# Kernel tuning notes

Hardware: AMD Instinct MI355X
Metric: run time of the kernel (lower is better)

Reference implementation:

```python
import math
import jax, jax.numpy as jnp
from jax import lax
import numpy as np

D_MODEL = 1024
BATCH = 32
SEQ = 256
DEPTH = 2
DEC_BATCH = 2
DEC_SEQ = 4096

F32 = jnp.float32
GRID_W = 64
POS_BASE = 10000.0
N_DIR = 2
N_EVEN = (DEPTH + 1) // 2
N_ODD = DEPTH // 2
N_MOD = 6
CHUNK = 64
SHORT_CONV = 3
NORM_EPS = 1e-6

A_HEAD_DIM = 128
A_WIDTH = D_MODEL // 2
A_HEADS = A_WIDTH // A_HEAD_DIM
A_FGATE_LO = 3.0
A_FGATE_HI = 6.0
A_COLS = (A_WIDTH, A_WIDTH, A_WIDTH, A_WIDTH, 2 * N_DIR * A_HEADS)
A_IN = sum(A_COLS)

B_HEAD_DIM = 64
B_WIDTH = D_MODEL // 2
B_HEADS = B_WIDTH // B_HEAD_DIM
B_DECAY_RANK = 64
B_AAA_RANK = 64
B_GATE_RANK = 128
B_DECAY_SCALE = 0.606531
B_W0_LO = -6.5
B_W0_HI = -1.5
B_LN_EPS = 64e-5
B_COLS = (B_WIDTH, B_WIDTH, B_WIDTH, N_DIR * B_DECAY_RANK, B_AAA_RANK, B_GATE_RANK)
B_IN = sum(B_COLS)
EVEN_IN = A_IN + B_IN

C_INNER = 2 * D_MODEL
C_HEAD_DIM = 64
C_HEADS = C_INNER // C_HEAD_DIM
C_GROUPS = 8
C_STATE = 128
C_BC = C_GROUPS * C_STATE
C_XBC = C_INNER + 2 * C_BC
ODD_COLS = (C_INNER, C_XBC, N_DIR * C_HEADS)
ODD_IN = sum(ODD_COLS)

FFN_HIDDEN = ((8 * D_MODEL + 3 * 256 - 1) // (3 * 256)) * 256


def split_last(x, sizes):
    return jnp.split(x, np.cumsum(sizes)[:-1].tolist(), axis=-1)


def rev(z, axis, backward):
    return jnp.flip(z, axis) if backward else z


def rms_norm(x, w):
    xf = x.astype(F32)
    y = xf * lax.rsqrt(jnp.mean(xf * xf, -1, keepdims=True) + NORM_EPS) * w.astype(F32)
    return y.astype(x.dtype)


def head_norm(x, w, b, eps):
    xf = x.astype(F32)
    xc = xf - jnp.mean(xf, -1, keepdims=True)
    y = xc * lax.rsqrt(jnp.mean(xc * xc, -1, keepdims=True) + eps) * w.astype(F32)
    return y if b is None else y + b.astype(F32)


def centred_dwconv(x, w, b):
    pad = w.shape[0] // 2
    y = lax.conv_general_dilated(x, w[:, None, :].astype(x.dtype), window_strides=(1,), padding=[(pad, pad)],
                                 dimension_numbers=('NWC', 'WIO', 'NWC'), feature_group_count=x.shape[-1])
    return y + b


def centred_shift(p, mu):
    prev = jnp.pad(p, ((0, 0), (1, 0), (0, 0)))[:, :-1]
    nxt = jnp.pad(p, ((0, 0), (0, 1), (0, 0)))[:, 1:]
    return p + mu * (0.5 * (prev + nxt) - p)


def to_heads(z, nh):
    b, t, w = z.shape
    return z.reshape(b, t, nh, w // nh).transpose(0, 2, 1, 3)


def grid_pos_embed(rows, dim):
    r = jnp.repeat(jnp.arange(rows, dtype=F32), GRID_W)
    col = jnp.tile(jnp.arange(GRID_W, dtype=F32), rows)
    nf = dim // 4
    freq = jnp.exp(-math.log(POS_BASE) * jnp.arange(nf, dtype=F32) / nf)
    ar, ac = r[:, None] * freq, col[:, None] * freq
    return jnp.concatenate([jnp.sin(ar), jnp.cos(ar), jnp.sin(ac), jnp.cos(ac)], -1)


def modulation(cvec, w, b):
    m = jax.nn.silu(cvec) @ w + b
    return [z[:, None, :] for z in jnp.split(m, N_MOD, axis=-1)]


def swiglu(h, w_in, w_out):
    gate, up = jnp.split(h @ w_in, 2, axis=-1)
    return (jax.nn.silu(gate) * up) @ w_out


def mlstm_chunkwise(q, k, v, log_i, log_f, c0, n0, m0):
    bsz, nh, t, dh = q.shape
    nc = t // CHUNK
    qc, kc, vc = (z.reshape(bsz, nh, nc, CHUNK, dh) for z in (q, k, v))
    li = log_i.reshape(bsz, nh, nc, CHUNK)
    b = jnp.cumsum(log_f.reshape(bsz, nh, nc, CHUNK), axis=-1)
    b_end = b[..., -1]
    e = b_end[..., None] - b + li
    m_loc = jnp.max(e, -1)
    w_loc = jnp.exp(e - m_loc[..., None])
    c_loc = jnp.einsum('bhcs,bhcsk,bhcsv->bhckv', w_loc, kc, vc)
    n_loc = jnp.einsum('bhcs,bhcsk->bhck', w_loc, kc)

    def step(carry, inp):
        c, n, m = carry
        be, ml, cl, nl = inp
        m_new = jnp.maximum(be + m, ml)
        dec, sc = jnp.exp(be + m - m_new), jnp.exp(ml - m_new)
        c_new = dec[..., None, None] * c + sc[..., None, None] * cl
        n_new = dec[..., None] * n + sc[..., None] * nl
        return (c_new, n_new, m_new), (c, n, m)

    xs = tuple(jnp.moveaxis(z, 2, 0) for z in (b_end, m_loc, c_loc, n_loc))
    (cf, nf, mf), (cs, ns, ms) = lax.scan(step, (c0, n0, m0), xs)
    cs, ns, ms = jnp.moveaxis(cs, 0, 2), jnp.moveaxis(ns, 0, 2), jnp.moveaxis(ms, 0, 2)
    g = b + ms[..., None]
    causal = jnp.tril(jnp.ones((CHUNK, CHUNK), bool))
    d = jnp.where(causal, b[..., :, None] - b[..., None, :] + li[..., None, :], -jnp.inf)
    m_out = jnp.maximum(g, jnp.max(d, -1))
    w_intra = jnp.exp(d - m_out[..., None])
    w_inter = jnp.exp(g - m_out)
    s = jnp.einsum('bhctk,bhcsk->bhcts', qc, kc) * w_intra
    num = jnp.einsum('bhcts,bhcsv->bhctv', s, vc) + w_inter[..., None] * jnp.einsum('bhctk,bhckv->bhctv', qc, cs)
    den = jnp.sum(s, -1) + w_inter * jnp.einsum('bhctk,bhck->bhct', qc, ns)
    h = num / jnp.maximum(jnp.abs(den), jnp.exp(-m_out))[..., None]
    return h.reshape(bsz, nh, t, dh), (cf, nf, mf)


def rwkv7_scan(r, decay, k, v, kk, a, s0):
    def step(s, inp):
        r_t, w_t, k_t, v_t, kk_t, a_t = inp
        s_kk = jnp.einsum('bhvk,bhk->bhv', s, kk_t)
        s = (s * w_t[:, :, None, :] - s_kk[..., :, None] * (kk_t * a_t)[:, :, None, :]
             + v_t[..., :, None] * k_t[:, :, None, :])
        return s, jnp.einsum('bhvk,bhk->bhv', s, r_t)

    xs = tuple(jnp.moveaxis(z, 1, 0) for z in (r, decay, k, v, kk, a))
    s_final, y = lax.scan(step, s0, xs)
    return jnp.moveaxis(y, 0, 1), s_final


def ssd_chunkwise(x, dt, a, bm, cm, s0):
    bsz, t, nh, hp = x.shape
    ng, nst = bm.shape[2], bm.shape[3]
    hr = nh // ng
    nc = t // CHUNK
    xc = x.reshape(bsz, nc, CHUNK, ng, hr, hp)
    dtc = dt.reshape(bsz, nc, CHUNK, ng, hr)
    bc = bm.reshape(bsz, nc, CHUNK, ng, nst)
    cc = cm.reshape(bsz, nc, CHUNK, ng, nst)
    cum = jnp.cumsum(dtc * a.reshape(ng, hr), axis=2)
    causal = jnp.tril(jnp.ones((CHUNK, CHUNK), bool))[:, :, None, None]
    seg = jnp.exp(jnp.where(causal, cum[:, :, :, None] - cum[:, :, None, :], -jnp.inf))
    dx = dtc[..., None] * xc
    cb = jnp.einsum('bctgn,bcsgn->bctsg', cc, bc)
    y_diag = jnp.einsum('bctsg,bctsgr,bcsgrp->bctgrp', cb, seg, dx)
    decay_end = jnp.exp(cum[:, :, -1:] - cum)
    s_loc = jnp.einsum('bclgn,bclgr,bclgrp->bcgrpn', bc, decay_end, dx)
    chunk_decay = jnp.exp(cum[:, :, -1])

    def step(s, inp):
        cd, sl = inp
        return cd[..., None, None] * s + sl, s

    s_fin, s_start = lax.scan(step, s0.reshape(bsz, ng, hr, hp, nst),
                              (jnp.moveaxis(chunk_decay, 1, 0), jnp.moveaxis(s_loc, 1, 0)))
    s_start = jnp.moveaxis(s_start, 0, 1)
    y_off = jnp.einsum('bctgn,bcgrpn,bctgr->bctgrp', cc, s_start, jnp.exp(cum))
    y = (y_diag + y_off).reshape(bsz, t, nh, hp)
    return y, s_fin.reshape(bsz, nh, hp, nst)


def even_mixer(h, init_state, w_in, a_conv_w, a_conv_b, a_gate_b, a_norm_w,
               b_mu, b_w0, b_w_up, b_a0, b_a_up, b_g_up, b_k_k, b_k_a, b_u, b_ln_w, b_ln_b, w_out):
    c0, n0, m0, s0 = init_state
    bsz, t, _ = h.shape
    proj = h @ w_in
    pa, pb = proj[..., :A_IN], proj[..., A_IN:]
    aq, ak, av, ao, agate = split_last(pa, A_COLS)
    qk = jax.nn.silu(centred_dwconv(jnp.concatenate([aq, ak], -1), a_conv_w, a_conv_b))
    aq, ak = jnp.split(qk.astype(F32), 2, axis=-1)
    q = to_heads(aq, A_HEADS)
    k = to_heads(ak, A_HEADS) * (A_HEAD_DIM ** -0.5)
    v = to_heads(av.astype(F32), A_HEADS)
    gates = (agate.reshape(bsz, t, 2, N_DIR, A_HEADS) + a_gate_b).astype(F32)
    log_i = jnp.moveaxis(gates[:, :, 0], 1, -1)
    log_f = jax.nn.log_sigmoid(jnp.moveaxis(gates[:, :, 1], 1, -1))
    ha = jnp.zeros_like(q)
    st_a = []
    for d in range(N_DIR):
        bw = d == 1
        hd, st = mlstm_chunkwise(rev(q, 2, bw), rev(k, 2, bw), rev(v, 2, bw), rev(log_i[:, d], 2, bw),
                                 rev(log_f[:, d], 2, bw), c0[:, d], n0[:, d], m0[:, d])
        ha = ha + rev(hd, 2, bw)
        st_a.append(st)
    ha = head_norm(ha, a_norm_w.reshape(A_HEADS, 1, A_HEAD_DIM), None, NORM_EPS)
    ya = ha.transpose(0, 2, 1, 3).reshape(bsz, t, A_WIDTH).astype(h.dtype) * jax.nn.sigmoid(ao)
    pb = centred_shift(pb, b_mu).astype(F32)
    br, bk, bv, bw_lo, ba_lo, bg_lo = split_last(pb, B_COLS)
    a = jax.nn.sigmoid(b_a0.astype(F32) + ba_lo @ b_a_up.astype(F32))
    g = jax.nn.sigmoid(bg_lo) @ b_g_up.astype(F32)
    kk = (bk * b_k_k).reshape(bsz, t, B_HEADS, B_HEAD_DIM)
    kk = kk / jnp.maximum(jnp.sqrt(jnp.sum(kk * kk, -1, keepdims=True)), 1e-12)
    kb = bk * (1.0 + (a - 1.0) * b_k_a)
    shp = (bsz, t, B_HEADS, B_HEAD_DIM)
    r, kb, vb, ah = br.reshape(shp), kb.reshape(shp), bv.reshape(shp), a.reshape(shp)
    yb = jnp.zeros_like(r)
    bonus = jnp.zeros_like(r)
    st_b = []
    for d, w_lo in enumerate(jnp.split(bw_lo, N_DIR, axis=-1)):
        bw = d == 1
        decay = jnp.exp(-B_DECAY_SCALE * jax.nn.sigmoid(b_w0[d] + jnp.tanh(w_lo) @ b_w_up[d].astype(F32))).reshape(shp)
        yd, sd = rwkv7_scan(*(rev(z, 1, bw) for z in (r, decay, kb, vb, kk, ah)), s0[:, d])
# ... rest of the reference not shown
```

## Files before the change

### kernel.hip

```cpp
#include <hip/hip_runtime.h>
#include <stdint.h>

typedef unsigned short bf16_t;
#define DEV __device__ __forceinline__

constexpr int M_ROWS = 16384;
constexpr int FFN_H = 2816;

DEV float bf2f(bf16_t v) { return __uint_as_float(((unsigned)v) << 16); }
DEV bf16_t f2bf(float f) { unsigned u = __float_as_uint(f); return (bf16_t)((u + 0x7fffu + ((u >> 16) & 1u)) >> 16); }
DEV float sigmoidf_(float x) { return __builtin_amdgcn_rcpf(1.f + __expf(-x)); }
DEV float siluf_(float x) { return x * __builtin_amdgcn_rcpf(1.f + __expf(-x)); }
DEV float logsigmoidf_(float x) { return fminf(x, 0.f) - log1pf(__expf(-fabsf(x))); }
DEV float softplusf_(float x) { return fmaxf(x, 0.f) + log1pf(__expf(-fabsf(x))); }
DEV float wave_sum(float v) {
#pragma unroll
    for (int o = 32; o > 0; o >>= 1) v += __shfl_xor(v, o);
    return v;
}
DEV float block_sum_256(float v, float* sm) {
    v = wave_sum(v);
    if ((threadIdx.x & 63) == 0) sm[threadIdx.x >> 6] = v;
    __syncthreads();
    float r = sm[0] + sm[1] + sm[2] + sm[3];
// ... 155 lines not shown
                            for (int m = 0; m < 4; ++m) { rp[m] = dpp_prev(acc[ai][bj][m][n][e]); rn[m] = dpp_next(acc[ai][bj][m][n][e]); }
#pragma unroll
                            for (int m = 0; m < 4; ++m) {
                                const float pv = f0 ? (m == 0 ? te[n][e] : rp[m == 0 ? 0 : m - 1]) : rp[m];
                                const float nv = f15 ? (m == 3 ? be[n][e] : rn[m == 3 ? 3 : m + 1]) : rn[m];
                                const float c = acc[ai][bj][m][n][e];
                                o[m][e] = c + w0[e] * (0.5f * (pv + nv) - c);
                            }
                        }
#pragma unroll
                        for (int m = 0; m < 4; ++m) { ow[m][n].x = cvt_pk_bf16(o[m][0], o[m][1]); ow[m][n].y = cvt_pk_bf16(o[m][2], o[m][3]); }
                    }
                }
#pragma unroll
                for (int m = 0; m < 4; ++m) {
                    const size_t row = (size_t)(row0 + ai * HALF + m * 16);
                    u32x4 w; w.x = ow[m][0].x; w.y = ow[m][0].y; w.z = ow[m][1].x; w.w = ow[m][1].y;
                    *(u32x4*)(O + row * ldo + c8) = w;
                    if (side && c8 >= side_lo && c8 < side_lo + side_n) { float* sp = side + row * side_n + (c8 - side_lo); *(f32x4*)sp = acc[ai][bj][m][0]; *(f32x4*)(sp + 4) = acc[ai][bj][m][1]; }
                }
            }
    }
};
__device__ __forceinline__ void store16_wt(void* p, u32x4 v) { asm volatile("global_store_dwordx4 %0, %1, off sc1\n\ts_nop 1" :: "v"(p), "v"(v) : "memory"); }
struct EpiSwiGLU {
    static constexpr bool PERM = true, AFTER_DRAIN = false;
    bf16_t* ACT; int ldo; bool wt;
    __device__ __forceinline__ void operator()(const f32x4 (&acc)[2][2][4][2], const Unit& u, int wr, int wc, int fr, int fq) const {
        const int row0 = u.pm * BM + wr * 64 + fr, col0 = u.pn * HALF + wc * 32 + 8 * fq;
#pragma unroll
        for (int ai = 0; ai < 2; ++ai)
#pragma unroll
            for (int m = 0; m < 4; ++m) {
                const size_t row = (size_t)(row0 + ai * HALF + m * 16);
                float o[8];
#pragma unroll
                for (int n = 0; n < 2; ++n)
#pragma unroll
                    for (int e = 0; e < 4; ++e) o[n * 4 + e] = pg_silu(acc[ai][0][m][n][e]) * acc[ai][1][m][n][e];
                u32x4 w; w.x = cvt_pk_bf16(o[0], o[1]); w.y = cvt_pk_bf16(o[2], o[3]); w.z = cvt_pk_bf16(o[4], o[5]); w.w = cvt_pk_bf16(o[6], o[7]);
                if (wt) store16_wt(ACT + row * ldo + col0, w); else *(u32x4*)(ACT + row * ldo + col0) = w;
            }
    }
};
struct EpiResid {
    static constexpr bool PERM = false, AFTER_DRAIN = false;
    float* X; const float* gate; const float* rowss; float rs_inv_n;
    __device__ __forceinline__ void operator()(const f32x4 (&acc)[2][2][4][2], const Unit& u, int wr, int wc, int fr, int fq) const {
        const int row0 = u.pm * BM + wr * 64 + fr, col0 = u.pn * BM + wc * 32 + 4 * fq;
        const float* g = gate + row_cls(u.pm * BM) * 6144;
        f32x4 gv[2][2];
#pragma unroll
        for (int bj = 0; bj < 2; ++bj)
#pragma unroll
            for (int n = 0; n < 2; ++n) gv[bj][n] = *(const f32x4*)(g + col0 + bj * HALF + n * 16);
#pragma unroll
        for (int ai = 0; ai < 2; ++ai)
#pragma unroll
            for (int m = 0; m < 4; ++m) {
                const size_t row = (size_t)(row0 + ai * HALF + m * 16);
                const float rs = rowss ? rsqrtf(rowss[row] * rs_inv_n + 1e-6f) : 1.f;
                float* xp = X + row * 1024 + col0;
#pragma unroll
                for (int bj = 0; bj < 2; ++bj)
#pragma unroll
                    for (int n = 0; n < 2; ++n) {
                        f32x4 x = *(const f32x4*)(xp + bj * HALF + n * 16);
                        x += gv[bj][n] * (acc[ai][bj][m][n] * rs);
                        *(f32x4*)(xp + bj * HALF + n * 16) = x;
                    }
            }
    }
};
struct EpiResidNorm {
    static constexpr bool PERM = true, AFTER_DRAIN = true;
    bf16_t* XB; float* OUT; const float* gate; const float* rowss; float rs_inv_n;
    float* RS; unsigned* cnt; unsigned* tmo;
    const float* nw; const float* mods; int sh_idx, sc_idx; bf16_t* H;
    unsigned* done;
    __device__ __forceinline__ void operator()(const f32x4 (&)[2][2][4][2], const Unit&, int, int, int, int) const {}
    __device__ __forceinline__ void fused(f32x4 (&acc)[2][2][4][2], const Unit& u, int wr, int wc, int fr, int fq, PG8_LAS unsigned char*, int, int) const {
        const int row0 = u.pm * BM + wr * 64 + fr, col0 = u.pn * BM + wc * 32 + 8 * fq;
        const int cls = row_cls(u.pm * BM);
        {
            const float* g = gate + cls * 6144;
            f32x4 gv[2][2];
#pragma unroll
            for (int bj = 0; bj < 2; ++bj)
#pragma unroll
                for (int n = 0; n < 2; ++n) gv[bj][n] = *(const f32x4*)(g + col0 + bj * HALF + n * 4);
            u32x4 xb[2][2]; float rsb[2];
            const float* rsrc = rowss ? rowss : RS;
#define ERN_LOAD(g_, slot_) do { const size_t row_ = (size_t)(row0 + ((g_) >> 2) * HALF + ((g_) & 3) * 16); const bf16_t* xp_ = XB + row_ * 1024 + col0; \
                _Pragma("unroll") for (int bj_ = 0; bj_ < 2; ++bj_) xb[slot_][bj_] = *(const u32x4*)(xp_ + bj_ * HALF); \
                rsb[slot_] = rsrc[row_]; } while (0)
            ERN_LOAD(0, 0);
// ... 63 lines not shown
        for (int bj = 0; bj < 2; ++bj) {
            const int c = col0 + bj * HALF;
#pragma unroll
            for (int ai = 0; ai < 2; ++ai)
#pragma unroll
                for (int m = 0; m < 4; ++m) {
                    const f32x4 o0 = acc[ai][bj][m][0] * rstd[ai][m] * wv[bj][0] + sv[bj][0], o1 = acc[ai][bj][m][1] * rstd[ai][m] * wv[bj][1] + sv[bj][1];
                    const size_t off = (size_t)(row0 + ai * HALF + m * 16) * 1024 + c;
                    if (mods) { u32x4 w; w.x = cvt_pk_bf16(o0[0], o0[1]); w.y = cvt_pk_bf16(o0[2], o0[3]); w.z = cvt_pk_bf16(o1[0], o1[1]); w.w = cvt_pk_bf16(o1[2], o1[3]); if (done) store16_wt(H + off, w); else *(u32x4*)(H + off) = w; }
                    else { *(f32x4*)(OUT + off) = o0; *(f32x4*)(OUT + off + 4) = o1; }
                }
        }
        if (done) {
            asm volatile("s_waitcnt vmcnt(0)" ::: "memory");
            __syncthreads();
            if (threadIdx.x == 0) (void)__hip_atomic_fetch_add(done + u.pm, 1u, __ATOMIC_RELAXED, __HIP_MEMORY_SCOPE_AGENT);
        }
        if (!mods && threadIdx.x == 0 && __hip_atomic_load(tmo, __ATOMIC_RELAXED, __HIP_MEMORY_SCOPE_AGENT) != 0u) OUT[(size_t)(u.pm * BM) * 1024 + u.pn * BM] = __builtin_nanf("");
    }
};
struct EpiGateZ {
    static constexpr bool PERM = true, AFTER_DRAIN = false;
    const bf16_t* YS; bf16_t* Y2; int ld; float* rowss;
    const bf16_t* YS2;
    __device__ __forceinline__ void operator()(const f32x4 (&acc)[2][2][4][2], const Unit& u, int wr, int wc, int fr, int fq) const {
        const int row0 = u.pm * BM + wr * 64 + fr, col0 = u.pn * BM + wc * 32 + 8 * fq;
        u32x4 yb[2][2], yc[2][2];
        const bool latt = u.pm >= 32; const float latw = latt ? 1.f : 0.f;
#define EGZ_LOAD(g_, slot_) do { const size_t row_ = (size_t)(row0 + ((g_) >> 2) * HALF + ((g_) & 3) * 16); \
            _Pragma("unroll") for (int bj_ = 0; bj_ < 2; ++bj_) { const int cgl_ = col0 + bj_ * HALF; \
                const size_t sl_ = (size_t)(((cgl_ >> 5) & 1) * 32 + (cgl_ >> 6)); const bf16_t* p1_ = YS + (sl_ * 16384 + row_) * 32 + (cgl_ & 31); \
                yb[slot_][bj_] = *(const u32x4*)p1_; yc[slot_][bj_] = *(const u32x4*)(latt ? YS2 + (sl_ * 8192 + (row_ - 8192)) * 32 + (cgl_ & 31) : p1_); } } while (0)
        EGZ_LOAD(0, 0);
#pragma unroll
        for (int g = 0; g < 8; ++g) {
            const int ai = g >> 2, m = g & 3, sl = g & 1;
            if (g < 7) EGZ_LOAD(g + 1, sl ^ 1);
            const size_t row = (size_t)(row0 + ai * HALF + m * 16);
            float ss = 0.f;
#pragma unroll
            for (int bj = 0; bj < 2; ++bj) {
                const size_t po = row * ld + col0 + bj * HALF;
                const u32x4 y = yb[sl][bj], y2 = yc[sl][bj];
                const unsigned yy[4] = {y.x, y.y, y.z, y.w}, yz[4] = {y2.x, y2.y, y2.z, y2.w};
                float o[8];
#pragma unroll
                for (int e = 0; e < 8; ++e) {
                    const float ys = __uint_as_float((e & 1) ? (yy[e >> 1] & 0xffff0000u) : (yy[e >> 1] << 16)) + latw * __uint_as_float((e & 1) ? (yz[e >> 1] & 0xffff0000u) : (yz[e >> 1] << 16));
                    const float z = acc[ai][bj][m][e >> 2][e & 3];
// ... 120 lines not shown
    }
    PG8_WAIT_V(0);
    if constexpr (!ALIGN_EPI) { if (wr == 0) PG8_BAR; }
    PG8_BAR;
    if constexpr (Epi::AFTER_DRAIN) { E.fused(acc, cur, wr, wc, fr, fq, lds, wid, lane); S.done(cur); }
#undef PG8_SA
#undef PG8_SB
#undef PG8_STAGE
#undef PG8_LDA
#undef PG8_LDB
#undef PG8_MMA
#undef PG8_WAIT_V
#undef PG8_WAIT_L
#undef PG8_BAR
#undef PG8_SCHED
}
}


struct ConvJob { const float* W; const float* kscale; bf16_t* WT; int ldw, K, Ndst, mode, c0, nvalid, item0, nitems; };
constexpr int MAX_CONV = 6;
struct ConvArgs { ConvJob j[MAX_CONV]; int njobs, total, pad0, pad1; };

DEV void conv_item(const ConvJob& J, int item, float* scr, int lane, bool wt = false) {
    const int nblk = J.Ndst / 32, kb = item / nblk, nb = item % nblk, k0 = 64 * kb, n0 = 32 * nb;
    int sc0, nv;
    if (J.mode == 0) { sc0 = J.c0 + n0; nv = J.nvalid - n0; } else { sc0 = ((n0 >> 7) & 1) * 2816 + (n0 >> 8) * 128 + (n0 & 127); nv = 32; }
    const int cc = lane & 31;
    const bool ok = cc < nv;
    const float* src = J.W + (size_t)(k0 + (lane >> 5)) * J.ldw + sc0 + (ok ? cc : 0);
    float v[32];
#pragma unroll
    for (int i = 0; i < 32; ++i) v[i] = src[(size_t)(2 * i) * J.ldw];
    if (J.kscale) {
#pragma unroll
        for (int i = 0; i < 32; ++i) v[i] *= J.kscale[k0 + 2 * i + (lane >> 5)];
    }
#pragma unroll
    for (int i = 0; i < 32; ++i) scr[(2 * i + (lane >> 5)) * 33 + cc] = ok ? v[i] : 0.f;
    asm volatile("s_waitcnt lgkmcnt(0)" ::: "memory");
    const int c = lane & 7;
#pragma unroll
    for (int j = 0; j < 4; ++j) {
        const int n = (lane >> 3) + 8 * j;
        const float* s = scr + (8 * c) * 33 + n;
        uint4 o;
        o.x = pg8::cvt_pk_bf16(s[0 * 33], s[1 * 33]); o.y = pg8::cvt_pk_bf16(s[2 * 33], s[3 * 33]);
        o.z = pg8::cvt_pk_bf16(s[4 * 33], s[5 * 33]); o.w = pg8::cvt_pk_bf16(s[6 * 33], s[7 * 33]);
        if (wt) { pg8::u32x4 ow; ow.x = o.x; ow.y = o.y; ow.z = o.z; ow.w = o.w; pg8::store16_wt(J.WT + (size_t)(n0 + n) * J.K + k0 + 8 * c, ow); }
        else *(uint4*)(J.WT + (size_t)(n0 + n) * J.K + k0 + 8 * c) = o;
    }
    asm volatile("s_waitcnt lgkmcnt(0)" ::: "memory");
}
DEV void conv_all(const ConvArgs& a, float* scr_wave, int gw, int ngw, int lane, bool wt = false) {
    for (int it = gw; it < a.total; it += ngw) {
#pragma unroll
        for (int ji = 0; ji < MAX_CONV; ++ji)
            if (ji < a.njobs && it >= a.j[ji].item0 && it < a.j[ji].item0 + a.j[ji].nitems) conv_item(a.j[ji], it - a.j[ji].item0, scr_wave, lane, wt);
    }
}

DEV uint2 pack4_bf16(float a, float b, float c, float d) { uint2 r; r.x = pg8::cvt_pk_bf16(a, b); r.y = pg8::cvt_pk_bf16(c, d); return r; }

DEV void unpack8(const uint4 raw, float (&f)[8]) {
    f[0] = __uint_as_float(raw.x << 16); f[1] = __uint_as_float(raw.x & 0xffff0000u);
    f[2] = __uint_as_float(raw.y << 16); f[3] = __uint_as_float(raw.y & 0xffff0000u);
    f[4] = __uint_as_float(raw.z << 16); f[5] = __uint_as_float(raw.z & 0xffff0000u);
    f[6] = __uint_as_float(raw.w << 16); f[7] = __uint_as_float(raw.w & 0xffff0000u);
}
DEV uint4 pack8(const float (&f)[8]) {
    uint4 w; w.x = pg8::cvt_pk_bf16(f[0], f[1]); w.y = pg8::cvt_pk_bf16(f[2], f[3]); w.z = pg8::cvt_pk_bf16(f[4], f[5]); w.w = pg8::cvt_pk_bf16(f[6], f[7]); return w;
}


DEV bf16_t* had_slab(bf16_t* A, bf16_t* B, int slab) { return slab < 28 ? A + (size_t)slab * M_ROWS * 32 : B + (size_t)(slab - 28) * M_ROWS * 32; }
DEV const bf16_t* had_slab(const bf16_t* A, const bf16_t* B, int slab) { return slab < 28 ? A + (size_t)slab * M_ROWS * 32 : B + (size_t)(slab - 28) * M_ROWS * 32; }
DEV void phase_embed(const float* xp, const float* xs, float* X, int gw, int ngw, int lane) {
    for (int row = gw; row < M_ROWS; row += ngw) {
        const float* src = row < 8192 ? xp + (size_t)row * 1024 : xs + (size_t)(row - 8192) * 1024;
        const int t = (row - 8192) & 4095;
#pragma unroll
// ... 1300 lines not shown
        __builtin_amdgcn_s_sleep(1);
        if ((++sp & 255u) == 0u) { if (xb_ld(&bar[XB_TMO])) break; if (sp > XB_SPIN_CAP) { atomicAdd(&bar[XB_TMO], 1u); break; } }
    }
    nloc = mine > 0u ? mine : 1u; nx = cnt > 0u ? cnt : 1u;
}
__device__ __forceinline__ void xcd_barrier(const XcdBarrier& b) {
    asm volatile("s_waitcnt vmcnt(0)" ::: "memory");
    __syncthreads();
    if (threadIdx.x == 0) {
        unsigned* bar = b.bar;
        __builtin_amdgcn_s_waitcnt(0);
        unsigned nloc = b.st[0], nx = b.st[1];
        if (nloc == 0u) { xcd_barrier_complete(bar, b.x, nloc, nx); b.st[0] = nloc; b.st[1] = nx; }
        const unsigned old = xb_add(&bar[XB_XSUB(b.x)], 1u);
        const unsigned gen = old / nloc;
        if (old + 1u == (gen + 1u) * nloc) {
            __builtin_amdgcn_fence(__ATOMIC_RELEASE, "agent");
            asm volatile("s_waitcnt vmcnt(0)" ::: "memory");
            const unsigned og = xb_add(&bar[XB_TOP], 1u);
            const unsigned tg = og / nx;
            if (og + 1u == (tg + 1u) * nx) xb_add(&bar[XB_TOPGEN], 1u);
            else XB_SPIN(xb_ld(&bar[XB_TOPGEN]) == tg, bar);
            __builtin_amdgcn_fence(__ATOMIC_ACQUIRE, "agent");
            xb_add(&bar[XB_XGEN(b.x)], 1u);
            asm volatile("s_waitcnt vmcnt(0)" ::: "memory");
        } else {
            XB_SPIN(xb_ld(&bar[XB_XGEN(b.x)]) == gen, bar);
            __builtin_amdgcn_fence(__ATOMIC_ACQUIRE, "agent");
            asm volatile("s_waitcnt vmcnt(0)" ::: "memory");
        }
    }
    __syncthreads();
}

constexpr int LDS_BYTES = 163840;
constexpr int LDS_MISC = 163328;
struct MegaArgs { const float* in[40]; float* out; unsigned char* ws; ConvArgs ca, cb, cc, cd, ce; };

__global__ void __launch_bounds__(512, 2) mega_fwd(MegaArgs a) {
    extern __shared__ __attribute__((aligned(16))) unsigned char lds[];
    const int G = (int)gridDim.x, blk = (int)blockIdx.x, ngw = G * 8;
    if (G != 256) { if (threadIdx.x == 0) a.out[(size_t)blk * 1024] = __builtin_nanf(""); return; }
#define TIDX() int tid = threadIdx.x; asm volatile("" : "+v"(tid)); const int lane = tid & 63, wave = __builtin_amdgcn_readfirstlane(tid >> 6), gw = blk * 8 + wave; (void)lane; (void)gw
    { TIDX(); for (int u = tid; u < (LDS_BYTES - LDS_MISC) / 4; u += 512) ((unsigned*)(lds + LDS_MISC))[u] = 0u; }
    __syncthreads();
    unsigned char* ws = a.ws;
    const size_t MiB = 1u << 20;
    XcdBarrier bar = xcd_barrier_post((unsigned*)ws, (volatile LAS unsigned*)(lds + LDS_MISC));
#define GRID_BAR() xcd_barrier(bar)
#define PANEL_WAIT(ctr) do { if (threadIdx.x == 0) { unsigned* c_ = (ctr) + (8 * (blk & 7) + ((blk >> 3) & 7));     \
        XB_SPIN(xb_ld(c_) < 4u, bar.bar); __builtin_amdgcn_fence(__ATOMIC_ACQUIRE, "agent"); asm volatile("s_waitcnt vmcnt(0)" ::: "memory"); } __syncthreads(); } while (0)

    const float* x_prompt = a.in[0]; const float* x_sample = a.in[1];
    const float* st_c = a.in[2]; const float* st_n = a.in[3]; const float* st_m = a.in[4]; const float* st_rwkv = a.in[5]; const float* st_ssd = a.in[6];
    const float* c = a.in[7]; const float* c_ctx = a.in[8]; const float* mod_w = a.in[9]; const float* mod_b = a.in[10]; const float* norm_w = a.in[11];
    const float* ev_a_conv_w = a.in[15]; const float* ev_a_conv_b = a.in[16]; const float* ev_a_gate_b = a.in[17]; const float* ev_a_norm_w = a.in[18];
    const float* ev_b_mu = a.in[19]; const float* ev_b_w0 = a.in[20]; const float* ev_b_w_up = a.in[21]; const float* ev_b_a0 = a.in[22]; const float* ev_b_a_up = a.in[23];
    const float* ev_b_g_up = a.in[24]; const float* ev_b_k_k = a.in[25]; const float* ev_b_k_a = a.in[26]; const float* ev_b_u = a.in[27];
    const float* ev_b_ln_w = a.in[28]; const float* ev_b_ln_b = a.in[29];
    const float* od_conv_w = a.in[32]; const float* od_conv_b = a.in[33]; const float* od_dt_bias = a.in[34]; const float* od_a_log = a.in[35]; const float* od_d = a.in[36];
    const float* final_norm_w = a.in[39];

    float* out = a.out;
    float* OUT = out;
    bf16_t* XB = (bf16_t*)(ws + 10 * MiB);
    float* o_mc = out + 16777216; float* o_mn = o_mc + 4194304; float* o_mm = o_mn + 32768; float* o_rw = o_mm + 256; float* o_ssd = o_rw + 2097152;
    unsigned char* wa = (unsigned char*)o_ssd;
    bf16_t* Wev_in = (bf16_t*)(wa); bf16_t* Wev_out = (bf16_t*)(wa + 8 * MiB); bf16_t* Wffn_in0 = (bf16_t*)(wa + 10 * MiB);
    bf16_t* Wffn_out0 = (bf16_t*)(wa + 21 * MiB); bf16_t* Wod_xbc = (bf16_t*)(wa + 27 * MiB);
    float* MODS = (float*)(ws + 1 * MiB); float* ROWSS = (float*)(ws + 1 * MiB + 512 * 1024); bf16_t* GUPT = (bf16_t*)(ws + 254 * MiB + 512 * 1024); bf16_t* UPT = (bf16_t*)(ws + 1 * MiB + 768 * 1024);
    float* TPOS = (float*)(ws + 246 * MiB); float* RS4 = (float*)(ws + 255 * MiB); unsigned* NCNT = (unsigned*)ws + 3584; unsigned* PDONE = (unsigned*)ws + 3904; unsigned* CVDONE = (unsigned*)ws + 3872;     unsigned* TMOW = (unsigned*)ws + XB_TMO; bf16_t* HB = (bf16_t*)(ws + 202 * MiB); bf16_t* YS2 = (bf16_t*)(a.out + 8388608); bf16_t* YBD2 = (bf16_t*)(a.out + 8388608);
    bf16_t* Wod_z = (bf16_t*)(ws + 2 * MiB); float* SIDE = (float*)(ws + 6 * MiB); bf16_t* H = (bf16_t*)out;
    bf16_t* P = (bf16_t*)(ws + 42 * MiB); bf16_t* Yev = (bf16_t*)(ws + 170 * MiB); bf16_t* HAD = (bf16_t*)(wa + 36 * MiB); bf16_t* HAD2 = (bf16_t*)(ws + 235 * MiB); bf16_t* YBD = (bf16_t*)(ws + 202 * MiB); float* RK = (float*)(ws + 234 * MiB); float* SMID = (float*)(ws + 234 * MiB + 524288); bf16_t* ZB = (bf16_t*)(ws + 240 * MiB);
    bf16_t* ACT0 = (bf16_t*)(ws + 42 * MiB);
    bf16_t* P2a = (bf16_t*)(ws + 42 * MiB); bf16_t* YS = (bf16_t*)(ws + 178 * MiB); float* HALO2 = (float*)(ws + 250 * MiB);     bf16_t* Y2 = (bf16_t*)(ws + 64 * MiB);
    bf16_t* Wod_out = (bf16_t*)(ws + 242 * MiB); bf16_t* Wffn_in1 = (bf16_t*)(ws + 46 * MiB); bf16_t* Wffn_out1 = (bf16_t*)(ws + 246 * MiB); bf16_t* ACT1 = (bf16_t*)(ws + 128 * MiB);
    const float* mods0 = MODS; const float* mods1 = MODS + 3 * 6144;
    PG8_LAS unsigned char* glds = (PG8_LAS unsigned char*)lds;

    { TIDX();
    conv_all(a.ca, (float*)lds + wave * (64 * 33), gw, ngw, lane);
    __syncthreads();
    phase_mods(c, c_ctx, mod_w, mod_b, MODS, lds, tid, blk, G);
    for (int i = blk * 512 + tid; i < M_ROWS; i += G * 512) { ROWSS[i] = 0.f; RS4[i] = 0.f; RS4[M_ROWS + i] = 0.f; RS4[2 * M_ROWS + i] = 0.f; RS4[3 * M_ROWS + i] = 0.f; }
    for (int i = blk * 512 + tid; i < 64 * 512; i += G * 512) {
        const int pos = i >> 9, jj = i & 511, ii = jj & 255;
        const float arg = (float)pos * expf(-9.210340371976184f * (float)ii / 256.f);
        TPOS[i] = (jj & 256) ? cosf(arg) : sinf(arg);
    }
    for (int i = blk * 512 + tid; i < 512 * 128; i += G * 512) GUPT[i] = f2bf(ev_b_g_up[(size_t)(i & 127) * 512 + (i >> 7)]);
    for (int i = blk * 512 + tid; i < 24 * 4096; i += G * 512) {
        const int tb = i >> 12, cc = (i >> 6) & 63, ii = i & 63;
        const float wv = tb < 8 ? ev_b_a_up[(size_t)ii * 512 + 64 * tb + cc] : ev_b_w_up[(size_t)(((tb - 8) >> 3) * 64 + ii) * 512 + 64 * ((tb - 8) & 7) + cc];
        UPT[i] = f2bf(wv);
    } }
    GRID_BAR();
    { TIDX(); phase_embed_norm(x_prompt, x_sample, TPOS, XB, norm_w + 0, mods0, 0, 1, H, gw, ngw, lane); }
    GRID_BAR();
    { TIDX(); stage_mix_weights(lds, 4096, 0, 1024, ev_a_conv_w, ev_a_conv_b, 2064, 1856, ev_b_mu, tid, blk, G); }
    { pg8::StaticOrder S; S.init(M_ROWS, 4096, G, blk);
      pg8::gemm_phase<pg8::EpiProjMix, pg8::StaticOrder, true, true>(glds, pg8::Gemm{H, Wev_in, M_ROWS, 4096, 1024}, S,
          pg8::EpiProjMix{P, PLD, SIDE, 2048, 16, HALO2, 0, 1024, ev_a_conv_w, ev_a_conv_b, 2064, 1856, ev_b_mu, (PG8_LAS float*)(glds + pg8::STAGE_BYTES)}); }
    GRID_BAR();
    { TIDX(); phase_mix_edges(P, PLD, HALO2, 0, 1024, ev_a_conv_w, ev_a_conv_b, 2064, 1856, ev_b_mu, tid, blk, G); }
    GRID_BAR();
    {
        unsigned* qctr = (unsigned*)(ws + 15360);
        volatile unsigned* qslot = (volatile unsigned*)(lds + LDS_MISC + 64);
        if (G >= 160) {
            if (blk < 96) {
                TIDX(); const int seg = 1 + blk / 32, idx = blk & 31, rem = idx & 15;
                job_rwkv_chunked(32 + (idx >> 4), rem >> 1, rem & 1, seg, lds, tid, P, ev_b_w0, UPT, ev_b_a0, ev_b_k_k, ev_b_k_a, ev_b_u, st_rwkv, YBD, RK, o_rw, SMID, ZB);
            } else if (blk < 160) {
                TIDX(); const int j = blk - 96, rem = j & 31;
                job_mlstm_chunked<1>(32 + (j >> 5), rem >> 3, (rem >> 1) & 3, rem & 1, lds, tid, P, SIDE, ev_a_gate_b, st_c, st_n, st_m, HAD, HAD2, o_mc, o_mn, o_mm);
            }
        }
        const int nlat = (G >= 160) ? 0 : 96;
        for (;;) {
// ... 3 lines not shown
            const int q = (int)*qslot;
            if (q >= 1024 + nlat) break;
            TIDX();
            if (q < nlat) {
                if (q < 32) { const int rem = q & 15; job_rwkv_chunked(32 + (q >> 4), rem >> 1, rem & 1, 0, lds, tid, P, ev_b_w0, UPT, ev_b_a0, ev_b_k_k, ev_b_k_a, ev_b_u, st_rwkv, YBD, RK, o_rw, SMID, ZB); }
                else { const int j = q - 32, rem = j & 31; job_mlstm_chunked<1>(32 + (j >> 5), rem >> 3, (rem >> 1) & 3, rem & 1, lds, tid, P, SIDE, ev_a_gate_b, st_c, st_n, st_m, HAD, HAD2, o_mc, o_mn, o_mm); }
            } else {
                const int p = q - nlat;
                if (p < 512) { const int rem = p & 15; job_rwkv_chunked(p >> 4, rem >> 1, rem & 1, 0, lds, tid, P, ev_b_w0, UPT, ev_b_a0, ev_b_k_k, ev_b_k_a, ev_b_u, st_rwkv, YBD, RK, o_rw, SMID, ZB); }
                else { const int jj = p - 512, rem = jj & 15; job_mlstm_chunked<2>(jj >> 4, rem >> 2, (rem >> 1) & 1, rem & 1, lds, tid, P, SIDE, ev_a_gate_b, st_c, st_n, st_m, HAD, HAD2, o_mc, o_mn, o_mm); }
            }
        }
    }
    GRID_BAR();
    { TIDX(); phase_even_combine_t(P, HAD, HAD2, YBD, SMID, ZB, RK, ev_a_norm_w, GUPT, ev_b_ln_w, ev_b_ln_b, Yev, lds, tid, blk, G);
      __syncthreads();
      if (blk < 128) conv_all(a.cc, (float*)lds + wave * (64 * 33), blk * 8 + wave, 128 * 8, lane); }
    GRID_BAR();
    { pg8::StaticOrder S; S.init(M_ROWS, 1024, G, blk);
      pg8::gemm_phase<pg8::EpiResidNorm, pg8::StaticOrder, true, true>(glds, pg8::Gemm{Yev, Wev_out, M_ROWS, 1024, 1024}, S,
          pg8::EpiResidNorm{XB, OUT, mods0 + 2 * 1024, nullptr, 0.f, RS4, NCNT, TMOW, norm_w + 1024, mods0, 3, 4, HB, PDONE}); }
    PANEL_WAIT(PDONE);
    { pg8::StaticOrder S; S.init(M_ROWS, 2 * FFN_H, G, blk);
      pg8::gemm_phase<pg8::EpiSwiGLU, pg8::StaticOrder, true, true>(glds, pg8::Gemm{HB, Wffn_in0, M_ROWS, 2 * FFN_H, 1024}, S, pg8::EpiSwiGLU{ACT0, FFN_H, true}); }
    if (blk >= 128) { TIDX(); conv_all(a.cd, (float*)lds + wave * (64 * 33), (blk - 128) * 8 + wave, 128 * 8, lane, true); }
    asm volatile("s_waitcnt vmcnt(0)" ::: "memory");
    __syncthreads();
    if (threadIdx.x == 0) { (void)xb_add(PDONE + 128 + (8 * (blk & 7) + ((blk >> 3) & 7)), 1u); if (blk >= 128) (void)xb_add(CVDONE, 1u);
        XB_SPIN(xb_ld(CVDONE) < 128u, bar.bar); }
    PANEL_WAIT(PDONE + 128);
    { pg8::StaticOrder S; S.init(M_ROWS, 1024, G, blk);
      pg8::gemm_phase<pg8::EpiResidNorm, pg8::StaticOrder, true, true>(glds, pg8::Gemm{ACT0, Wffn_out0, M_ROWS, 1024, FFN_H}, S,
          pg8::EpiResidNorm{XB, OUT, mods0 + 5 * 1024, nullptr, 0.f, RS4 + M_ROWS, NCNT + 64, TMOW, norm_w + 2048, mods1, 0, 1, H, nullptr}); }
    GRID_BAR();
    { TIDX(); stage_mix_weights(lds, 4096, 0, 4096, od_conv_w, od_conv_b, 0, 0, od_conv_w, tid, blk, G); }
    { pg8::StaticOrder S; S.init(M_ROWS, 4096, G, blk);
      pg8::gemm_phase<pg8::EpiProjMix, pg8::StaticOrder, true, true>(glds, pg8::Gemm{H, Wod_xbc, M_ROWS, 4096, 1024}, S,
          pg8::EpiProjMix{P2a, P2LD, nullptr, 0, 0, HALO2, 0, 4096, od_conv_w, od_conv_b, 0, 0, od_conv_w, (PG8_LAS float*)(glds + pg8::STAGE_BYTES)}); }
    GRID_BAR();
    { TIDX(); phase_dt(H, Wod_xbc + (size_t)4096 * 1024, SIDE, lds, tid, blk, G);
      phase_mix_edges(P2a, P2LD, HALO2, 0, 4096, od_conv_w, od_conv_b, 0, 0, od_conv_w, tid, blk, G); }
    GRID_BAR();
    {
        TIDX();
        if (G == 256) {
            if (blk < 128) {
                const int x = blk & 7, slot = blk >> 3, set = x * 4 + (slot >> 2), member = slot & 3, dd = set & 1;
                job_ssd_1dir(32 + (set >> 4), ((set >> 1) & 7) * 4 + member, dd, lds, tid, P2a, SIDE, od_dt_bias, od_a_log, od_d, st_ssd, dd ? YS2 : YS, dd ? 8192 : M_ROWS, dd ? 8192 : 0);
                __syncthreads();
            } else {
                const int b2 = blk - 128, x = b2 & 7, slot = b2 >> 3, member = slot & 3;
                for (int k = 0; k < 8; ++k) {
                    const int sg = k * 32 + x * 4 + (slot >> 2);
                    job_ssd_chunked<2>(sg >> 3, (sg & 7) * 4 + member, 0, lds, tid, P2a, SIDE, od_dt_bias, od_a_log, od_d, st_ssd, YS, o_ssd);
                    __syncthreads();
                }
            }
        } else {
            for (int j = blk; j < 2176; j += G) {
                const int jj = j < 128 ? j : j - 128;
                job_ssd_chunked<1>(j < 128 ? 32 + (jj >> 6) : (jj >> 6), (jj >> 1) & 31, jj & 1, lds, tid, P2a, SIDE, od_dt_bias, od_a_log, od_d, st_ssd, YS, o_ssd);
                __syncthreads();
            }
        }
    }
    GRID_BAR();
    { TIDX(); conv_all(a.cb, (float*)lds + wave * (64 * 33), gw, ngw, lane); }
    __syncthreads();
    { pg8::StaticOrder S; S.init(M_ROWS, 2048, G, blk);
      pg8::gemm_phase<pg8::EpiGateZ, pg8::StaticOrder, true, true>(glds, pg8::Gemm{H, Wod_z, M_ROWS, 2048, 1024}, S, pg8::EpiGateZ{YS, Y2, 2048, ROWSS, YS2}); }
    GRID_BAR();
    { pg8::StaticOrder S; S.init(M_ROWS, 1024, G, blk);
      pg8::gemm_phase<pg8::EpiResidNorm, pg8::StaticOrder, true, true>(glds, pg8::Gemm{Y2, Wod_out, M_ROWS, 1024, 2048}, S,
          pg8::EpiResidNorm{XB, OUT, mods1 + 2 * 1024, ROWSS, 1.f / 2048.f, RS4 + 2 * M_ROWS, NCNT + 128, TMOW, norm_w + 3072, mods1, 3, 4, H, PDONE + 64}); }
    PANEL_WAIT(PDONE + 64);
    { pg8::StaticOrder S; S.init(M_ROWS, 2 * FFN_H, G, blk);
      pg8::gemm_phase<pg8::EpiSwiGLU, pg8::StaticOrder, true, true>(glds, pg8::Gemm{H, Wffn_in1, M_ROWS, 2 * FFN_H, 1024}, S, pg8::EpiSwiGLU{ACT1, FFN_H, false}); }
    if (blk >= 128) { TIDX(); conv_all(a.ce, (float*)lds + wave * (64 * 33), (blk - 128) * 8 + wave, 128 * 8, lane); }
    GRID_BAR();
    { pg8::StaticOrder S; S.init(M_ROWS, 1024, G, blk);
      pg8::gemm_phase<pg8::EpiResidNorm, pg8::StaticOrder, true, true>(glds, pg8::Gemm{ACT1, Wffn_out1, M_ROWS, 1024, FFN_H}, S,
          pg8::EpiResidNorm{XB, OUT, mods1 + 5 * 1024, nullptr, 0.f, RS4 + 3 * M_ROWS, NCNT + 192, TMOW, final_norm_w, nullptr, 0, 0, nullptr, nullptr}); }
}

static void add_conv(ConvArgs& a, const float* W, const float* kscale, bf16_t* WT, int ldw, int K, int Ndst, int mode, int c0, int nvalid) {
    ConvJob& j = a.j[a.njobs++];
    j.W = W; j.kscale = kscale; j.WT = WT; j.ldw = ldw; j.K = K; j.Ndst = Ndst; j.mode = mode; j.c0 = c0; j.nvalid = nvalid;
    j.item0 = a.total; j.nitems = (K / 64) * (Ndst / 32); a.total += j.nitems;
}

extern "C" void kernel_launch(void* const* d_in, const int* in_sizes, int n_in, void* d_out, int out_size, void* d_ws, size_t ws_size, hipStream_t stream) {
    static int grid = 0;
    if (grid == 0) {
        int dev = 0, cus = 0;
        if (hipGetDevice(&dev) != hipSuccess || hipDeviceGetAttribute(&cus, hipDeviceAttributeMultiprocessorCount, dev) != hipSuccess) cus = 256;
        (void)hipFuncSetAttribute((const void*)mega_fwd, hipFuncAttributeMaxDynamicSharedMemorySize, LDS_BYTES);
        (void)hipGetLastError();
        grid = (cus <= 0 || cus >= 256) ? 256 : cus;
    }
    MegaArgs a{};
// ... 20 lines not shown
```

Before: 1.604 ms.

## Replace full grid barriers with split arrive/wait barriers to overlap independent work

Adds a split-phase XCD barrier (arrive early, wait late) and uses it in three spots. Weight conversion now runs between arrive and wait at the start. phase_dt runs before the wait ahead of the SSD edge mix. The z-gate GEMM starts before the SSD scan finishes, and only tiles that need the SSD output (pn<4) spin on a flag. The earlier per-panel counter and write-through-store scheme for the FFN0 conv overlap goes back to a plain grid barrier, and the second-level XCD barrier loses its per-XCD generation counter. The aim is to hide barrier latency behind independent work, at the cost of more complex flag-based synchronisation and some risk of ordering bugs.

```diff
diff --git a/kernel.hip b/kernel.hip
--- a/kernel.hip
+++ b/kernel.hip
@@ -201,10 +201,9 @@
             }
     }
 };
-__device__ __forceinline__ void store16_wt(void* p, u32x4 v) { asm volatile("global_store_dwordx4 %0, %1, off sc1\n\ts_nop 1" :: "v"(p), "v"(v) : "memory"); }
 struct EpiSwiGLU {
     static constexpr bool PERM = true, AFTER_DRAIN = false;
-    bf16_t* ACT; int ldo; bool wt;
+    bf16_t* ACT; int ldo;
     __device__ __forceinline__ void operator()(const f32x4 (&acc)[2][2][4][2], const Unit& u, int wr, int wc, int fr, int fq) const {
         const int row0 = u.pm * BM + wr * 64 + fr, col0 = u.pn * HALF + wc * 32 + 8 * fq;
 #pragma unroll
@@ -218,7 +217,7 @@
 #pragma unroll
                     for (int e = 0; e < 4; ++e) o[n * 4 + e] = pg_silu(acc[ai][0][m][n][e]) * acc[ai][1][m][n][e];
                 u32x4 w; w.x = cvt_pk_bf16(o[0], o[1]); w.y = cvt_pk_bf16(o[2], o[3]); w.z = cvt_pk_bf16(o[4], o[5]); w.w = cvt_pk_bf16(o[6], o[7]);
-                if (wt) store16_wt(ACT + row * ldo + col0, w); else *(u32x4*)(ACT + row * ldo + col0) = w;
+                *(u32x4*)(ACT + row * ldo + col0) = w;
             }
     }
 };
@@ -251,6 +250,7 @@
             }
     }
 };
+__device__ __forceinline__ void store16_wt(void* p, u32x4 v) { asm volatile("global_store_dwordx4 %0, %1, off sc1\n\ts_nop 1" :: "v"(p), "v"(v) : "memory"); }
 struct EpiResidNorm {
     static constexpr bool PERM = true, AFTER_DRAIN = true;
     bf16_t* XB; float* OUT; const float* gate; const float* rowss; float rs_inv_n;
@@ -360,9 +360,21 @@
 struct EpiGateZ {
     static constexpr bool PERM = true, AFTER_DRAIN = false;
     const bf16_t* YS; bf16_t* Y2; int ld; float* rowss;
+    unsigned* topgen; unsigned* tmo;
     const bf16_t* YS2;
     __device__ __forceinline__ void operator()(const f32x4 (&acc)[2][2][4][2], const Unit& u, int wr, int wc, int fr, int fq) const {
         const int row0 = u.pm * BM + wr * 64 + fr, col0 = u.pn * BM + wc * 32 + 8 * fq;
+        if (topgen && u.pn < 4) {
+            if (threadIdx.x == 0) {
+                unsigned sp = 0;
+                while (__hip_atomic_load(topgen, __ATOMIC_RELAXED, __HIP_MEMORY_SCOPE_AGENT) == 0u) {
+                    __builtin_amdgcn_s_sleep(1);
+                    if ((++sp & 255u) == 0u) { if (__hip_atomic_load(tmo, __ATOMIC_RELAXED, __HIP_MEMORY_SCOPE_AGENT)) break; if (sp > (1u << 25)) { atomicAdd(tmo, 1u); break; } }
+                }
+                __builtin_amdgcn_fence(__ATOMIC_ACQUIRE, "agent");
+            }
+            __builtin_amdgcn_s_barrier();
+        }
         u32x4 yb[2][2], yc[2][2];
         const bool latt = u.pm >= 32; const float latw = latt ? 1.f : 0.f;
 #define EGZ_LOAD(g_, slot_) do { const size_t row_ = (size_t)(row0 + ((g_) >> 2) * HALF + ((g_) & 3) * 16); \
@@ -529,7 +541,7 @@
 constexpr int MAX_CONV = 6;
 struct ConvArgs { ConvJob j[MAX_CONV]; int njobs, total, pad0, pad1; };
 
-DEV void conv_item(const ConvJob& J, int item, float* scr, int lane, bool wt = false) {
+DEV void conv_item(const ConvJob& J, int item, float* scr, int lane) {
     const int nblk = J.Ndst / 32, kb = item / nblk, nb = item % nblk, k0 = 64 * kb, n0 = 32 * nb;
     int sc0, nv;
     if (J.mode == 0) { sc0 = J.c0 + n0; nv = J.nvalid - n0; } else { sc0 = ((n0 >> 7) & 1) * 2816 + (n0 >> 8) * 128 + (n0 & 127); nv = 32; }
@@ -554,16 +566,15 @@
         uint4 o;
         o.x = pg8::cvt_pk_bf16(s[0 * 33], s[1 * 33]); o.y = pg8::cvt_pk_bf16(s[2 * 33], s[3 * 33]);
         o.z = pg8::cvt_pk_bf16(s[4 * 33], s[5 * 33]); o.w = pg8::cvt_pk_bf16(s[6 * 33], s[7 * 33]);
-        if (wt) { pg8::u32x4 ow; ow.x = o.x; ow.y = o.y; ow.z = o.z; ow.w = o.w; pg8::store16_wt(J.WT + (size_t)(n0 + n) * J.K + k0 + 8 * c, ow); }
-        else *(uint4*)(J.WT + (size_t)(n0 + n) * J.K + k0 + 8 * c) = o;
+        *(uint4*)(J.WT + (size_t)(n0 + n) * J.K + k0 + 8 * c) = o;
     }
     asm volatile("s_waitcnt lgkmcnt(0)" ::: "memory");
 }
-DEV void conv_all(const ConvArgs& a, float* scr_wave, int gw, int ngw, int lane, bool wt = false) {
+DEV void conv_all(const ConvArgs& a, float* scr_wave, int gw, int ngw, int lane) {
     for (int it = gw; it < a.total; it += ngw) {
 #pragma unroll
         for (int ji = 0; ji < MAX_CONV; ++ji)
-            if (ji < a.njobs && it >= a.j[ji].item0 && it < a.j[ji].item0 + a.j[ji].nitems) conv_item(a.j[ji], it - a.j[ji].item0, scr_wave, lane, wt);
+            if (ji < a.njobs && it >= a.j[ji].item0 && it < a.j[ji].item0 + a.j[ji].nitems) conv_item(a.j[ji], it - a.j[ji].item0, scr_wave, lane);
     }
 }
 
@@ -1910,10 +1921,9 @@
             if (og + 1u == (tg + 1u) * nx) xb_add(&bar[XB_TOPGEN], 1u);
             else XB_SPIN(xb_ld(&bar[XB_TOPGEN]) == tg, bar);
             __builtin_amdgcn_fence(__ATOMIC_ACQUIRE, "agent");
-            xb_add(&bar[XB_XGEN(b.x)], 1u);
             asm volatile("s_waitcnt vmcnt(0)" ::: "memory");
         } else {
-            XB_SPIN(xb_ld(&bar[XB_XGEN(b.x)]) == gen, bar);
+            XB_SPIN(xb_ld(&bar[XB_TOPGEN]) == gen, bar);
             __builtin_amdgcn_fence(__ATOMIC_ACQUIRE, "agent");
             asm volatile("s_waitcnt vmcnt(0)" ::: "memory");
         }
@@ -1925,6 +1935,34 @@
 constexpr int LDS_MISC = 163328;
 struct MegaArgs { const float* in[40]; float* out; unsigned char* ws; ConvArgs ca, cb, cc, cd, ce; };
 
+#define XB2_XSUB(s, j) (3456 + 32 * (s) + (j))
+#define XB2_TOP(s)     (3456 + 32 * (s) + 16)
+#define XB2_TOPGEN(s)  (3456 + 32 * (s) + 17)
+__device__ __forceinline__ void xcd_split_arrive(const XcdBarrier& b, int s) {
+    asm volatile("s_waitcnt vmcnt(0)" ::: "memory");
+    __syncthreads();
+    if (threadIdx.x == 0) {
+        unsigned* bar = b.bar;
+        __builtin_amdgcn_s_waitcnt(0);
+        unsigned nloc = b.st[0], nx = b.st[1];
+        if (nloc == 0u) { xcd_barrier_complete(bar, b.x, nloc, nx); b.st[0] = nloc; b.st[1] = nx; }
+        const unsigned old = xb_add(&bar[XB2_XSUB(s, b.x)], 1u);
+        if (old + 1u == nloc) {
+            __builtin_amdgcn_fence(__ATOMIC_RELEASE, "agent");
+            asm volatile("s_waitcnt vmcnt(0)" ::: "memory");
+            const unsigned og = xb_add(&bar[XB2_TOP(s)], 1u);
+            if (og + 1u == nx) (void)xb_add(&bar[XB2_TOPGEN(s)], 1u);
+        }
+    }
+}
+__device__ __forceinline__ void xcd_split_wait(const XcdBarrier& b, int s) {
+    if (threadIdx.x == 0) {
+        XB_SPIN(xb_ld(&b.bar[XB2_TOPGEN(s)]) == 0u, b.bar);
+        __builtin_amdgcn_fence(__ATOMIC_ACQUIRE, "agent");
+        asm volatile("s_waitcnt vmcnt(0)" ::: "memory");
+    }
+    __syncthreads();
+}
 __global__ void __launch_bounds__(512, 2) mega_fwd(MegaArgs a) {
     extern __shared__ __attribute__((aligned(16))) unsigned char lds[];
     const int G = (int)gridDim.x, blk = (int)blockIdx.x, ngw = G * 8;
@@ -1957,7 +1995,7 @@
     bf16_t* Wev_in = (bf16_t*)(wa); bf16_t* Wev_out = (bf16_t*)(wa + 8 * MiB); bf16_t* Wffn_in0 = (bf16_t*)(wa + 10 * MiB);
     bf16_t* Wffn_out0 = (bf16_t*)(wa + 21 * MiB); bf16_t* Wod_xbc = (bf16_t*)(wa + 27 * MiB);
     float* MODS = (float*)(ws + 1 * MiB); float* ROWSS = (float*)(ws + 1 * MiB + 512 * 1024); bf16_t* GUPT = (bf16_t*)(ws + 254 * MiB + 512 * 1024); bf16_t* UPT = (bf16_t*)(ws + 1 * MiB + 768 * 1024);
-    float* TPOS = (float*)(ws + 246 * MiB); float* RS4 = (float*)(ws + 255 * MiB); unsigned* NCNT = (unsigned*)ws + 3584; unsigned* PDONE = (unsigned*)ws + 3904; unsigned* CVDONE = (unsigned*)ws + 3872;     unsigned* TMOW = (unsigned*)ws + XB_TMO; bf16_t* HB = (bf16_t*)(ws + 202 * MiB); bf16_t* YS2 = (bf16_t*)(a.out + 8388608); bf16_t* YBD2 = (bf16_t*)(a.out + 8388608);
+    float* TPOS = (float*)(ws + 246 * MiB); float* RS4 = (float*)(ws + 255 * MiB); unsigned* NCNT = (unsigned*)ws + 3584; unsigned* PDONE = (unsigned*)ws + 3904; unsigned* TMOW = (unsigned*)ws + XB_TMO; bf16_t* HB = (bf16_t*)(ws + 202 * MiB); bf16_t* YS2 = (bf16_t*)(a.out + 8388608); bf16_t* YBD2 = (bf16_t*)(a.out + 8388608);
     bf16_t* Wod_z = (bf16_t*)(ws + 2 * MiB); float* SIDE = (float*)(ws + 6 * MiB); bf16_t* H = (bf16_t*)out;
     bf16_t* P = (bf16_t*)(ws + 42 * MiB); bf16_t* Yev = (bf16_t*)(ws + 170 * MiB); bf16_t* HAD = (bf16_t*)(wa + 36 * MiB); bf16_t* HAD2 = (bf16_t*)(ws + 235 * MiB); bf16_t* YBD = (bf16_t*)(ws + 202 * MiB); float* RK = (float*)(ws + 234 * MiB); float* SMID = (float*)(ws + 234 * MiB + 524288); bf16_t* ZB = (bf16_t*)(ws + 240 * MiB);
     bf16_t* ACT0 = (bf16_t*)(ws + 42 * MiB);
@@ -1967,8 +2005,6 @@
     PG8_LAS unsigned char* glds = (PG8_LAS unsigned char*)lds;
 
     { TIDX();
-    conv_all(a.ca, (float*)lds + wave * (64 * 33), gw, ngw, lane);
-    __syncthreads();
     phase_mods(c, c_ctx, mod_w, mod_b, MODS, lds, tid, blk, G);
     for (int i = blk * 512 + tid; i < M_ROWS; i += G * 512) { ROWSS[i] = 0.f; RS4[i] = 0.f; RS4[M_ROWS + i] = 0.f; RS4[2 * M_ROWS + i] = 0.f; RS4[3 * M_ROWS + i] = 0.f; }
     for (int i = blk * 512 + tid; i < 64 * 512; i += G * 512) {
@@ -1981,8 +2017,10 @@
         const int tb = i >> 12, cc = (i >> 6) & 63, ii = i & 63;
         const float wv = tb < 8 ? ev_b_a_up[(size_t)ii * 512 + 64 * tb + cc] : ev_b_w_up[(size_t)(((tb - 8) >> 3) * 64 + ii) * 512 + 64 * ((tb - 8) & 7) + cc];
         UPT[i] = f2bf(wv);
-    } }
-    GRID_BAR();
+    }
+    xcd_split_arrive(bar, 0);
+    conv_all(a.ca, (float*)lds + wave * (64 * 33), gw, ngw, lane);
+    xcd_split_wait(bar, 0); }
     { TIDX(); phase_embed_norm(x_prompt, x_sample, TPOS, XB, norm_w + 0, mods0, 0, 1, H, gw, ngw, lane); }
     GRID_BAR();
     { TIDX(); stage_mix_weights(lds, 4096, 0, 1024, ev_a_conv_w, ev_a_conv_b, 2064, 1856, ev_b_mu, tid, blk, G); }
@@ -2032,13 +2070,9 @@
           pg8::EpiResidNorm{XB, OUT, mods0 + 2 * 1024, nullptr, 0.f, RS4, NCNT, TMOW, norm_w + 1024, mods0, 3, 4, HB, PDONE}); }
     PANEL_WAIT(PDONE);
     { pg8::StaticOrder S; S.init(M_ROWS, 2 * FFN_H, G, blk);
-      pg8::gemm_phase<pg8::EpiSwiGLU, pg8::StaticOrder, true, true>(glds, pg8::Gemm{HB, Wffn_in0, M_ROWS, 2 * FFN_H, 1024}, S, pg8::EpiSwiGLU{ACT0, FFN_H, true}); }
-    if (blk >= 128) { TIDX(); conv_all(a.cd, (float*)lds + wave * (64 * 33), (blk - 128) * 8 + wave, 128 * 8, lane, true); }
-    asm volatile("s_waitcnt vmcnt(0)" ::: "memory");
-    __syncthreads();
-    if (threadIdx.x == 0) { (void)xb_add(PDONE + 128 + (8 * (blk & 7) + ((blk >> 3) & 7)), 1u); if (blk >= 128) (void)xb_add(CVDONE, 1u);
-        XB_SPIN(xb_ld(CVDONE) < 128u, bar.bar); }
-    PANEL_WAIT(PDONE + 128);
+      pg8::gemm_phase<pg8::EpiSwiGLU, pg8::StaticOrder, true, true>(glds, pg8::Gemm{HB, Wffn_in0, M_ROWS, 2 * FFN_H, 1024}, S, pg8::EpiSwiGLU{ACT0, FFN_H}); }
+    if (blk >= 128) { TIDX(); conv_all(a.cd, (float*)lds + wave * (64 * 33), (blk - 128) * 8 + wave, 128 * 8, lane); }
+    GRID_BAR();
     { pg8::StaticOrder S; S.init(M_ROWS, 1024, G, blk);
       pg8::gemm_phase<pg8::EpiResidNorm, pg8::StaticOrder, true, true>(glds, pg8::Gemm{ACT0, Wffn_out0, M_ROWS, 1024, FFN_H}, S,
           pg8::EpiResidNorm{XB, OUT, mods0 + 5 * 1024, nullptr, 0.f, RS4 + M_ROWS, NCNT + 64, TMOW, norm_w + 2048, mods1, 0, 1, H, nullptr}); }
@@ -2047,8 +2081,9 @@
     { pg8::StaticOrder S; S.init(M_ROWS, 4096, G, blk);
       pg8::gemm_phase<pg8::EpiProjMix, pg8::StaticOrder, true, true>(glds, pg8::Gemm{H, Wod_xbc, M_ROWS, 4096, 1024}, S,
           pg8::EpiProjMix{P2a, P2LD, nullptr, 0, 0, HALO2, 0, 4096, od_conv_w, od_conv_b, 0, 0, od_conv_w, (PG8_LAS float*)(glds + pg8::STAGE_BYTES)}); }
-    GRID_BAR();
+    xcd_split_arrive(bar, 1);
     { TIDX(); phase_dt(H, Wod_xbc + (size_t)4096 * 1024, SIDE, lds, tid, blk, G);
+      xcd_split_wait(bar, 1);
       phase_mix_edges(P2a, P2LD, HALO2, 0, 4096, od_conv_w, od_conv_b, 0, 0, od_conv_w, tid, blk, G); }
     GRID_BAR();
     {
@@ -2074,18 +2109,17 @@
             }
         }
     }
-    GRID_BAR();
+    xcd_split_arrive(bar, 2);
+    { pg8::StaticOrder S; S.init(M_ROWS, 2048, G, blk);
+      pg8::gemm_phase<pg8::EpiGateZ, pg8::StaticOrder, true, true>(glds, pg8::Gemm{H, Wod_z, M_ROWS, 2048, 1024}, S, pg8::EpiGateZ{YS, Y2, 2048, ROWSS, bar.bar + XB2_TOPGEN(2), bar.bar + XB_TMO, YS2}); }
     { TIDX(); conv_all(a.cb, (float*)lds + wave * (64 * 33), gw, ngw, lane); }
-    __syncthreads();
-    { pg8::StaticOrder S; S.init(M_ROWS, 2048, G, blk);
-      pg8::gemm_phase<pg8::EpiGateZ, pg8::StaticOrder, true, true>(glds, pg8::Gemm{H, Wod_z, M_ROWS, 2048, 1024}, S, pg8::EpiGateZ{YS, Y2, 2048, ROWSS, YS2}); }
     GRID_BAR();
     { pg8::StaticOrder S; S.init(M_ROWS, 1024, G, blk);
       pg8::gemm_phase<pg8::EpiResidNorm, pg8::StaticOrder, true, true>(glds, pg8::Gemm{Y2, Wod_out, M_ROWS, 1024, 2048}, S,
           pg8::EpiResidNorm{XB, OUT, mods1 + 2 * 1024, ROWSS, 1.f / 2048.f, RS4 + 2 * M_ROWS, NCNT + 128, TMOW, norm_w + 3072, mods1, 3, 4, H, PDONE + 64}); }
     PANEL_WAIT(PDONE + 64);
     { pg8::StaticOrder S; S.init(M_ROWS, 2 * FFN_H, G, blk);
-      pg8::gemm_phase<pg8::EpiSwiGLU, pg8::StaticOrder, true, true>(glds, pg8::Gemm{H, Wffn_in1, M_ROWS, 2 * FFN_H, 1024}, S, pg8::EpiSwiGLU{ACT1, FFN_H, false}); }
+      pg8::gemm_phase<pg8::EpiSwiGLU, pg8::StaticOrder, true, true>(glds, pg8::Gemm{H, Wffn_in1, M_ROWS, 2 * FFN_H, 1024}, S, pg8::EpiSwiGLU{ACT1, FFN_H}); }
     if (blk >= 128) { TIDX(); conv_all(a.ce, (float*)lds + wave * (64 * 33), (blk - 128) * 8 + wave, 128 * 8, lane); }
     GRID_BAR();
     { pg8::StaticOrder S; S.init(M_ROWS, 1024, G, blk);
```

Result: no change. 1.580 ms (-1.5%).
